# Kernel optimization log

Hardware: AMD Instinct MI355X
Metric: run time of the kernel (lower is better)

## Reference

```python
import math, functools
import jax, jax.numpy as jnp
from jax import lax

D_MODEL = 1024
BATCH = 8
SEQ = 2048
DEPTH = 1
DEC_BATCH = 32
DEC_SEQ = 8
PAST_LEN = 8192
PAGE_SIZE = 128

N_HEADS = 8
N_KV_HEADS = 2
HEAD_DIM = 64
GROUP = N_HEADS // N_KV_HEADS
ATTN_WIDTH = N_HEADS * HEAD_DIM
KV_WIDTH = N_KV_HEADS * HEAD_DIM
ATTN_SCALE = HEAD_DIM ** -0.5
N_IDX_HEADS = 4
IDX_DIM = 64
IDX_SCALE = (IDX_DIM * N_IDX_HEADS) ** -0.5
TOPK_MAX = 256
Q_BLOCK = 128
N_BUCKETS = 32
MAX_DISTANCE = 128
D_CONV = 512
CONV_WIDTH = 3
N_KEYS = 128
N_EXPERTS = N_KEYS * N_KEYS
PEER_HEADS = 8
PEER_KEY_DIM = 128
PEER_HALF = PEER_KEY_DIM // 2
PEER_TOPK_HALF = 16
PEER_TOPK = 16
PEER_BLOCK = 128
DN_ALPHA = (2 * DEPTH) ** 0.25
DN_BETA = (8 * DEPTH) ** -0.25
LN_EPS = 1e-5
MIX_WIDTHS = (ATTN_WIDTH, KV_WIDTH, KV_WIDTH, N_IDX_HEADS * IDX_DIM, N_IDX_HEADS, IDX_DIM,
              D_CONV, D_CONV, D_CONV, D_MODEL, D_MODEL)
D_MIX_IN = sum(MIX_WIDTHS)


def layer_norm(x, g, b):
    xf = x.astype(jnp.float32)
    mu = jnp.mean(xf, axis=-1, keepdims=True)
    var = jnp.mean(jnp.square(xf - mu), axis=-1, keepdims=True)
    return ((xf - mu) * lax.rsqrt(var + LN_EPS)).astype(x.dtype) * g + b


def split_columns(proj):
    parts, start = [], 0
    for w in MIX_WIDTHS:
        parts.append(proj[..., start:start + w])
        start += w
    return parts


def t5_bucket(dist):
    n = jnp.maximum(dist, 0)
    max_exact = N_BUCKETS // 2
    nf = jnp.maximum(n, 1).astype(jnp.float32)
    large = max_exact + (jnp.log(nf / max_exact) / math.log(MAX_DISTANCE / max_exact)
                         * (N_BUCKETS - max_exact)).astype(jnp.int32)
    large = jnp.minimum(large, N_BUCKETS - 1)
    return jnp.where(n < max_exact, n, large)


def indexer_scores(qi, wi, ki, q_pos, k_pos):
    dots = jnp.einsum('bqhd,bld->bqhl', qi, ki).astype(jnp.float32)
    s = jnp.einsum('bqhl,bqh->bql', jax.nn.relu(dots), wi.astype(jnp.float32)) * IDX_SCALE
    mask = k_pos[None, :] <= q_pos[:, None]
    return jnp.where(mask[None], s, -jnp.inf)


def sparse_attend(q, kg, vg, q_pos, sel, rel_bias):
    logits = jnp.einsum('bqgrd,bqkgd->bqgrk', q, kg).astype(jnp.float32) * ATTN_SCALE
    dist = q_pos[None, :, None] - sel
    bias = rel_bias[t5_bucket(dist)]
    bias = bias.reshape(*sel.shape, N_KV_HEADS, GROUP).transpose(0, 1, 3, 4, 2)
    logits = jnp.where((dist >= 0)[:, :, None, None, :], logits + bias.astype(jnp.float32), -jnp.inf)
    p = jax.nn.softmax(logits, axis=-1).astype(vg.dtype)
    o = jnp.einsum('bqgrk,bqkgd->bqgrd', p, vg)
    return o.reshape(o.shape[0], o.shape[1], ATTN_WIDTH)


def attn_prompt(q, k, v, qi, wi, ki, rel_bias):
    B, S = q.shape[0], q.shape[1]
    n_sel = min(TOPK_MAX, S // 4)
    nblk = S // Q_BLOCK
    k_pos = jnp.arange(S)

    def block(args):
        qb, qib, wib, q_pos = args
        scores = indexer_scores(qib, wib, ki, q_pos, k_pos)
        _, sel = lax.top_k(scores, n_sel)
        kg = jax.vmap(lambda kk, ii: kk[ii])(k, sel)
        vg = jax.vmap(lambda vv, ii: vv[ii])(v, sel)
        return sparse_attend(qb, kg, vg, q_pos, sel, rel_bias)

    def to_blocks(a):
        return jnp.swapaxes(a.reshape(B, nblk, Q_BLOCK, *a.shape[2:]), 0, 1)

    pos = jnp.arange(S).reshape(nblk, Q_BLOCK)
    out = lax.map(block, (to_blocks(q), to_blocks(qi), to_blocks(wi), pos))
    return jnp.swapaxes(out, 0, 1).reshape(B, S, ATTN_WIDTH)


def gather_paged(pool, page_table, new_rows, sel):
    B, T, K = sel.shape
    past = page_table.shape[1] * PAGE_SIZE
    is_past = sel < past
    p = jnp.minimum(sel, past - 1)
    phys = jnp.take_along_axis(page_table, (p // PAGE_SIZE).reshape(B, T * K), axis=1).reshape(B, T, K)
    from_past = pool[phys, p % PAGE_SIZE]
    j = jnp.clip(sel - past, 0, new_rows.shape[1] - 1)
    from_new = jax.vmap(lambda n, i: n[i])(new_rows, j)
    return jnp.where(is_past[..., None, None], from_past, from_new)


def attn_sample(q, k_new, v_new, qi, wi, ki_new, cache_k, cache_v, cache_ki, page_table, rel_bias):
    B, T = q.shape[0], q.shape[1]
    past = page_table.shape[1] * PAGE_SIZE
    L = past + T
    n_sel = min(TOPK_MAX, L // 4)
    ki_past = cache_ki[page_table].reshape(B, past, IDX_DIM)
    ki_all = jnp.concatenate([ki_past, ki_new], axis=1)
    q_pos = past + jnp.arange(T)
    scores = indexer_scores(qi, wi, ki_all, q_pos, jnp.arange(L))
    _, sel = lax.top_k(scores, n_sel)
    kg = gather_paged(cache_k, page_table, k_new, sel)
    vg = gather_paged(cache_v, page_table, v_new, sel)
    return sparse_attend(q, kg, vg, q_pos, sel, rel_bias)


def short_conv(bg, cg, xin, prev, conv_w, conv_b):
    u = cg * xin
    up = jnp.concatenate([prev, u], axis=1)
    T = u.shape[1]
    y = conv_b + sum(up[:, j:j + T] * conv_w[j] for j in range(CONV_WIDTH))
    return bg * y, up[:, up.shape[1] - (CONV_WIDTH - 1):]


def peer_ffn(h, wq, k1, k2, u_tab, v_tab):
    lead = h.shape[:-1]
    hf = h.reshape(-1, D_MODEL)
    n = hf.shape[0]
    hf = jnp.pad(hf, ((0, (-n) % PEER_BLOCK), (0, 0)))

    def block(hb):
        q = (hb @ wq).reshape(-1, PEER_HEADS, 2, PEER_HALF)
        s1 = jnp.einsum('nhd,kd->nhk', q[:, :, 0], k1).astype(jnp.float32)
        s2 = jnp.einsum('nhd,kd->nhk', q[:, :, 1], k2).astype(jnp.float32)
        v1, i1 = lax.top_k(s1, PEER_TOPK_HALF)
        v2, i2 = lax.top_k(s2, PEER_TOPK_HALF)
        cand = (v1[..., :, None] + v2[..., None, :]).reshape(*v1.shape[:-1], -1)
        cidx = (i1[..., :, None] * N_KEYS + i2[..., None, :]).reshape(*i1.shape[:-1], -1)
        sv, si = lax.top_k(cand, PEER_TOPK)
        eidx = jnp.take_along_axis(cidx, si, axis=-1)
        g = jax.nn.softmax(sv, axis=-1)
        a = jnp.einsum('nd,nhkd->nhk', hb, u_tab[eidx])
        act = (jax.nn.gelu(a.astype(jnp.float32)) * g).astype(hb.dtype)
        return jnp.einsum('nhk,nhkd->nd', act, v_tab[eidx])

    out = lax.map(block, hf.reshape(-1, PEER_BLOCK, D_MODEL))
    return out.reshape(-1, D_MODEL)[:n].reshape(*lead, D_MODEL)


def decoder_layer(x, c, prev_conv, attn_fn, w_ada, b_ada, w_in, conv_w, conv_b, w_o_attn, w_o_conv,
                  w_out, ln1_g, ln1_b, ln2_g, ln2_b, peer_wq, peer_k1, peer_k2, peer_u, peer_v):
    B, T = x.shape[0], x.shape[1]
    mod = (c @ w_ada + b_ada)[:, None, :]
    sh1, sc1, g1, sh2, sc2, g2 = jnp.split(mod, 6, axis=-1)
    h = x * (1 + sc1) + sh1
    q, k, v, qi, wi, ki, bg, cg, xin, ga, gb = split_columns(h @ w_in)
    q = q.reshape(B, T, N_KV_HEADS, GROUP, HEAD_DIM)
    k = k.reshape(B, T, N_KV_HEADS, HEAD_DIM)
    v = v.reshape(B, T, N_KV_HEADS, HEAD_DIM)
    qi = qi.reshape(B, T, N_IDX_HEADS, IDX_DIM)
    o_attn = attn_fn(q, k, v, qi, wi, ki)
    o_conv, conv_state = short_conv(bg, cg, xin, prev_conv, conv_w, conv_b)
    merged = jax.nn.sigmoid(ga) * (o_attn @ w_o_attn) + jax.nn.sigmoid(gb) * (o_conv @ w_o_conv)
    x = layer_norm(DN_ALPHA * x + g1 * (merged @ w_out), ln1_g, ln1_b)
    h2 = x * (1 + sc2) + sh2
    x = layer_norm(DN_ALPHA * x + g2 * peer_ffn(h2, peer_wq, peer_k1, peer_k2, peer_u, peer_v), ln2_g, ln2_b)
    return x, k, v, ki, conv_state


def setup_inputs(seed: int = 0) -> dict:
    key = jax.random.key(seed)
    ks = jax.random.split(key, 32)
    f32 = jnp.float32

    def nrm(k, shape, s=1.0):
        return jax.random.normal(k, shape, f32) * s

    n_pages = PAST_LEN // PAGE_SIZE
    n_used = DEC_BATCH * n_pages
    n_pool = n_used + max(1, n_used // 4)
    page_table = jax.random.permutation(ks[0], n_pool)[:n_used].reshape(DEC_BATCH, n_pages).astype(jnp.int32)
    return {
        "x_prompt": nrm(ks[1], (BATCH, SEQ, D_MODEL)),
        "x_sample": nrm(ks[2], (DEC_BATCH, DEC_SEQ, D_MODEL)),
        "c_prompt": nrm(ks[3], (BATCH, D_MODEL)),
        "c_sample": nrm(ks[4], (DEC_BATCH, D_MODEL)),
        "cache_k": nrm(ks[5], (DEPTH, n_pool, PAGE_SIZE, N_KV_HEADS, HEAD_DIM)),
        "cache_v": nrm(ks[6], (DEPTH, n_pool, PAGE_SIZE, N_KV_HEADS, HEAD_DIM)),
        "cache_kidx": nrm(ks[7], (DEPTH, n_pool, PAGE_SIZE, IDX_DIM)),
        "state_conv": nrm(ks[8], (DEPTH, DEC_BATCH, CONV_WIDTH - 1, D_CONV)),
        "page_table": page_table,
        "rel_bias": nrm(ks[9], (N_BUCKETS, N_HEADS), 0.5),
        "w_ada": nrm(ks[10], (DEPTH, D_MODEL, 6 * D_MODEL), 0.5 * D_MODEL ** -0.5),
        "b_ada": nrm(ks[11], (DEPTH, 6 * D_MODEL), 0.01),
        "w_in": nrm(ks[12], (DEPTH, D_MODEL, D_MIX_IN), D_MODEL ** -0.5),
        "conv_w": nrm(ks[13], (DEPTH, CONV_WIDTH, D_CONV), CONV_WIDTH ** -0.5),
        "conv_b": nrm(ks[14], (DEPTH, D_CONV), 0.01),
        "w_o_attn": nrm(ks[15], (DEPTH, ATTN_WIDTH, D_MODEL), DN_BETA * ATTN_WIDTH ** -0.5),
        "w_o_conv": nrm(ks[16], (DEPTH, D_CONV, D_MODEL), DN_BETA * D_CONV ** -0.5),
        "w_out": nrm(ks[17], (DEPTH, D_MODEL, D_MODEL), DN_BETA * D_MODEL ** -0.5),
        "ln1_g": 1.0 + nrm(ks[18], (DEPTH, D_MODEL), 0.02),
        "ln1_b": nrm(ks[19], (DEPTH, D_MODEL), 0.02),
        "ln2_g": 1.0 + nrm(ks[20], (DEPTH, D_MODEL), 0.02),
        "ln2_b": nrm(ks[21], (DEPTH, D_MODEL), 0.02),
        "peer_wq": nrm(ks[22], (DEPTH, D_MODEL, PEER_HEADS * PEER_KEY_DIM), D_MODEL ** -0.5),
        "peer_k1": nrm(ks[23], (DEPTH, N_KEYS, PEER_HALF), PEER_HALF ** -0.5),
        "peer_k2": nrm(ks[24], (DEPTH, N_KEYS, PEER_HALF), PEER_HALF ** -0.5),
        "peer_u": nrm(ks[25], (DEPTH, N_EXPERTS, D_MODEL), D_MODEL ** -0.5),
        "peer_v": nrm(ks[26], (DEPTH, N_EXPERTS, D_MODEL), DN_BETA * (PEER_HEADS * PEER_TOPK) ** -0.5),
    }


def reference(x_prompt, x_sample, c_prompt, c_sample, cache_k, cache_v, cache_kidx, state_conv, page_table,
              rel_bias, w_ada, b_ada, w_in, conv_w, conv_b, w_o_attn, w_o_conv, w_out, ln1_g, ln1_b,
              ln2_g, ln2_b, peer_wq, peer_k1, peer_k2, peer_u, peer_v):
    xp, xs = x_prompt, x_sample
    kp_l, vp_l, kip_l, cp_l, ks_l, vs_l, kis_l, cs_l = [], [], [], [], [], [], [], []
    for l in range(DEPTH):
        lw = (w_ada[l], b_ada[l], w_in[l], conv_w[l], conv_b[l], w_o_attn[l], w_o_conv[l], w_out[l],
              ln1_g[l], ln1_b[l], ln2_g[l], ln2_b[l], peer_wq[l], peer_k1[l], peer_k2[l], peer_u[l], peer_v[l])
        prev0 = jnp.zeros((xp.shape[0], CONV_WIDTH - 1, D_CONV), xp.dtype)
        fn_p = functools.partial(attn_prompt, rel_bias=rel_bias)
# ... rest of the reference not shown
```

## Files before the change

kernel.hip:

```cpp
#include <hip/hip_runtime.h>
#include <cstdio>
#include <cstdint>

#ifndef N_LAUNCHES
#define N_LAUNCHES 1
#endif

typedef unsigned short bf16_t;
typedef short bf16x8 __attribute__((ext_vector_type(8)));
typedef float f32x4 __attribute__((ext_vector_type(4)));
typedef float f32x16 __attribute__((ext_vector_type(16)));
typedef unsigned u32x4 __attribute__((ext_vector_type(4)));
typedef unsigned u32x2 __attribute__((ext_vector_type(2)));
#define LAS __attribute__((address_space(3)))

constexpr int D = 1024, NB_P = 8, SEQ = 2048, NB_S = 32, TS = 8, PAST = 8192, PAGE = 128, NPAGES = 64;
constexpr int NTP = NB_P * SEQ;
constexpr int NTS = NB_S * TS;
constexpr int NT = NTP + NTS;
constexpr int NMIX = 4676, NMIXP = 4736;
constexpr int C_Q = 0, C_K = 512, C_V = 640, C_QI = 768, C_KI = 1024, C_BG = 1088, C_CG = 1600, C_XIN = 2112, C_GA = 2624, C_GB = 3648, C_WI = 4672;
constexpr int NSEL = 256;
constexpr float ATTN_SCALE = 0.125f, IDX_SCALE = 0.0625f;
constexpr float DN_ALPHA = 1.189207115002721f, LN_EPS = 1e-5f;
// ... 1196 lines not shown
            for (int d = 0; d < 3; ++d) { const int mm = (m - d >= 0) ? m - d : 0; n_cg[d] = *(const u32x4*)(F.PROJ + (size_t)mm * NMIXP + C_CG + c0); n_xi[d] = *(const u32x4*)(F.PROJ + (size_t)mm * NMIXP + C_XIN + c0); }
            n_bg = *(const u32x4*)(F.PROJ + (size_t)m * NMIXP + C_BG + c0);
        };
        { const int m = F.bid * 8 + F.wave; fetch(m < NT ? m : 0); }
        for (int m = F.bid * 8 + F.wave; m < NT; m += stride) {
            u32x4 cg[3], xi[3]; const u32x4 bg = n_bg;
#pragma unroll
            for (int d = 0; d < 3; ++d) { cg[d] = n_cg[d]; xi[d] = n_xi[d]; }
            fetch(m + stride < NT ? m + stride : m);
            int t, T_, bsm; if (m < NTP) { t = m & 2047; T_ = SEQ; bsm = m >> 11; } else { t = (m - NTP) & 7; T_ = TS; bsm = (m - NTP) >> 3; }
            float u[3][8];
#pragma unroll
            for (int d = 0; d < 3; ++d) {
                if (t - d >= 0) {
#pragma unroll
                    for (int e = 0; e < 4; ++e) { u[d][2 * e] = bflo(cg[d][e]) * bflo(xi[d][e]); u[d][2 * e + 1] = bfhi(cg[d][e]) * bfhi(xi[d][e]); }
                } else if (m >= NTP) {
                    const float* pv = F.state_conv + ((size_t)bsm * 2 + (2 + t - d)) * 512 + c0;
#pragma unroll
                    for (int e = 0; e < 8; ++e) u[d][e] = pv[e];
                } else {
#pragma unroll
                    for (int e = 0; e < 8; ++e) u[d][e] = 0.f;
                }
            }
            float y[8];
#pragma unroll
            for (int e = 0; e < 8; ++e) {
                const float yy = cbv[e] + cw0[e] * u[2][e] + cw1[e] * u[1][e] + cw2[e] * u[0][e];
                const float bgv = (e & 1) ? bfhi(bg[e >> 1]) : bflo(bg[e >> 1]);
                y[e] = bgv * yy;
            }
            *(u32x4*)(F.OCONV + (size_t)m * 512 + c0) = (u32x4){cvt_pk_bf16(y[0], y[1]), cvt_pk_bf16(y[2], y[3]), cvt_pk_bf16(y[4], y[5]), cvt_pk_bf16(y[6], y[7])};
            if (t >= T_ - 2) {
                float* o = (m < NTP ? F.out + O_CP : F.out + O_CS) + ((size_t)bsm * 2 + (t - (T_ - 2))) * 512 + c0;
                const int rowi = (m < NTP) ? bsm * 2 + (t - (T_ - 2)) : 2 * NB_P + bsm * 2 + (t - (T_ - 2));
                const float* cx = (const float*)(F.ws + WS_CGX) + (size_t)rowi * 1024 + c0;
                const f32x4 ca = *(const f32x4*)cx, cb2 = *(const f32x4*)(cx + 4), xa = *(const f32x4*)(cx + 512), xb = *(const f32x4*)(cx + 516);
                *(f32x4*)o = ca * xa; *(f32x4*)(o + 4) = cb2 * xb;
            }
        }
    }
}

#define P5_EPI(A1, A2) { \
            const f32x4 va = ACC4(A1), vc = ACC4(A2); \
            const u32x2 ga = *(const u32x2*)(F.PROJ + (size_t)m * NMIXP + C_GA + n), gb = *(const u32x2*)(F.PROJ + (size_t)m * NMIXP + C_GB + n); \
            f32x4 o; \
            o[0] = sigmoidf_(bflo(ga[0])) * va[0] + sigmoidf_(bflo(gb[0])) * vc[0]; \
            o[1] = sigmoidf_(bfhi(ga[0])) * va[1] + sigmoidf_(bfhi(gb[0])) * vc[1]; \
            o[2] = sigmoidf_(bflo(ga[1])) * va[2] + sigmoidf_(bflo(gb[1])) * vc[2]; \
            o[3] = sigmoidf_(bfhi(ga[1])) * va[3] + sigmoidf_(bfhi(gb[1])) * vc[3]; \
            *(u32x2*)(F.MERGED + (size_t)m * D + n) = pk4(o); }
struct P5aBody {
    const Frame* Fp;
    __device__ __forceinline__ void operator()(int m, int n, const f32x4 v) const { *(u32x2*)(Fp->MERGED + (size_t)m * D + n) = pk4(v); }
};
struct P5bBody {
    const Frame* Fp;
    __device__ __forceinline__ void operator()(int m, int n, const f32x4 v) const {
        const Frame& F = *Fp;
        const u32x2 ga = *(const u32x2*)(F.PROJ + (size_t)m * NMIXP + C_GA + n), gb = *(const u32x2*)(F.PROJ + (size_t)m * NMIXP + C_GB + n);
        const u32x2 pa = *(const u32x2*)(F.MERGED + (size_t)m * D + n);
        const f32x4 o = (f32x4){sigmoidf_(bflo(ga[0])) * bflo(pa[0]) + sigmoidf_(bflo(gb[0])) * v[0], sigmoidf_(bfhi(ga[0])) * bfhi(pa[0]) + sigmoidf_(bfhi(gb[0])) * v[1],
                                sigmoidf_(bflo(ga[1])) * bflo(pa[1]) + sigmoidf_(bflo(gb[1])) * v[2], sigmoidf_(bfhi(ga[1])) * bfhi(pa[1]) + sigmoidf_(bfhi(gb[1])) * v[3]};
        *(u32x2*)(F.MERGED + (size_t)m * D + n) = pk4(o);
    }
};
__device__ __forceinline__ void p5_gemm_merge(const Frame& F) {
    {
        pg8::StaticOrder S; S.init(NTP, D, F.G, F.bid);
        { pg8::Gemm g{F.OATT, F.WOA, NTP, D, 512}; pg8::EpiRC<P5aBody> E{P5aBody{&F}}; pg8::gemm_phase<pg8::EpiRC<P5aBody>, pg8::StaticOrder, true, true>(F.lds, g, S, E); }
        asm volatile("s_waitcnt vmcnt(0)" ::: "memory"); __syncthreads();
        { pg8::Gemm g{F.OCONV, F.WOC, NTP, D, 512}; pg8::EpiRC<P5bBody> E{P5bBody{&F}}; pg8::gemm_phase<pg8::EpiRC<P5bBody>, pg8::StaticOrder, true, true>(F.lds, g, S, E); }
    }
    for (int sl = F.bid; sl < NTS / 8 * (D / BN); sl += F.G) {
        const int m0 = NTP + (sl >> 3) * 8, n0 = (sl & 7) * BN;
        f32x16 s1[1][1], s2[1][1];
        gemm_slice8(F, s1, F.OATT, 512, F.WOA, 512, 512, m0, n0);
        gemm_slice8(F, s2, F.OCONV, 512, F.WOC, 512, 512, m0, n0);
        SLICE_EPI_LOOP(P5_EPI(s1, s2))
    }
}
#define P6_EPI(A1) { \
            const f32x4 v = ACC4(A1); \
            const f32x4 xv = *(const f32x4*)(x_row(F, m) + n); \
            const f32x4 g1 = *(const f32x4*)(F.MOD + (size_t)mod_row(m) * 6144 + 2048 + n); \
            *(f32x4*)(F.T1 + (size_t)m * D + n) = xv * DN_ALPHA + g1 * v; }
struct P6Body {
    const Frame* Fp;
    __device__ __forceinline__ void operator()(int m, int n, const f32x4 v) const {
        const Frame& F = *Fp;
        const f32x4 xv = *(const f32x4*)(F.x_p + (size_t)m * D + n);
        const f32x4 g1 = *(const f32x4*)(F.MOD + (size_t)(m >> 11) * 6144 + 2048 + n);
        *(f32x4*)(F.T1 + (size_t)m * D + n) = xv * DN_ALPHA + g1 * v;
    }
};
__device__ __forceinline__ void p6_gemm_out(const Frame& F) {
    {
        pg8::Gemm g{F.MERGED, F.WOUT, NTP, D, D}; pg8::StaticOrder S; S.init(NTP, D, F.G, F.bid);
        pg8::EpiRC<P6Body> E{P6Body{&F}}; pg8::gemm_phase<pg8::EpiRC<P6Body>, pg8::StaticOrder, true, true>(F.lds, g, S, E);
    }
    for (int sl = F.bid; sl < NTS / 8 * (D / BN); sl += F.G) {
        const int m0 = NTP + (sl >> 3) * 8, n0 = (sl & 7) * BN;
        f32x16 s1[1][1];
        gemm_slice8(F, s1, F.MERGED, D, F.WOUT, D, D, m0, n0);
        SLICE_EPI_LOOP(P6_EPI(s1))
    }
}
__device__ __forceinline__ void p7_ln1(const Frame& F) {
    f32x4 lg[4], lb[4];
#pragma unroll
    for (int i = 0; i < 4; ++i) { const int e = (i >> 1) * 512 + F.lane * 8 + (i & 1) * 4; lg[i] = *(const f32x4*)(F.ln1_g + e); lb[i] = *(const f32x4*)(F.ln1_b + e); }
    const int stride = F.G * 8;
    f32x4 vn[4], scn[4], shn[4];
    {
        const int m = F.bid * 8 + F.wave; const float* mr = F.MOD + (size_t)mod_row(m < NT ? m : 0) * 6144;
#pragma unroll
        for (int i = 0; i < 4; ++i) { const int e = (i >> 1) * 512 + F.lane * 8 + (i & 1) * 4; vn[i] = *(const f32x4*)(F.T1 + (size_t)(m < NT ? m : 0) * D + e); scn[i] = *(const f32x4*)(mr + 4096 + e); shn[i] = *(const f32x4*)(mr + 3072 + e); }
    }
    for (int m = F.bid * 8 + F.wave; m < NT; m += stride) {
        float* tr = F.T1 + (size_t)m * D;
        f32x4 v[4], sc2[4], sh2[4]; float s = 0.f;
#pragma unroll
        for (int i = 0; i < 4; ++i) { v[i] = vn[i]; sc2[i] = scn[i]; sh2[i] = shn[i]; s += v[i][0] + v[i][1] + v[i][2] + v[i][3]; }
        {
            const int mn = (m + stride < NT) ? m + stride : m; const float* mrn = F.MOD + (size_t)mod_row(mn) * 6144;
#pragma unroll
            for (int i = 0; i < 4; ++i) { const int e = (i >> 1) * 512 + F.lane * 8 + (i & 1) * 4; vn[i] = *(const f32x4*)(F.T1 + (size_t)mn * D + e); scn[i] = *(const f32x4*)(mrn + 4096 + e); shn[i] = *(const f32x4*)(mrn + 3072 + e); }
        }
        const float mean = wave_sum(s) * (1.f / D);
        float q = 0.f;
#pragma unroll
        for (int i = 0; i < 4; ++i) { v[i] = v[i] - mean; q += v[i][0] * v[i][0] + v[i][1] * v[i][1] + v[i][2] * v[i][2] + v[i][3] * v[i][3]; }
        const float rstd = rsqrtf(wave_sum(q) * (1.f / D) + LN_EPS);
        f32x4 hv[2][2];
#pragma unroll
        for (int hlf = 0; hlf < 2; ++hlf) {
            const int e = hlf * 512 + F.lane * 8;
            f32x4 a = v[2 * hlf] * rstd * lg[2 * hlf] + lb[2 * hlf];
            f32x4 b = v[2 * hlf + 1] * rstd * lg[2 * hlf + 1] + lb[2 * hlf + 1];
            *(f32x4*)(tr + e) = a; *(f32x4*)(tr + e + 4) = b;
            const f32x4 ha = a * (sc2[2 * hlf] + 1.f) + sh2[2 * hlf];
            const f32x4 hb = b * (sc2[2 * hlf + 1] + 1.f) + sh2[2 * hlf + 1];
            *(u32x4*)(F.H2 + (size_t)m * D + e) = (u32x4){cvt_pk_bf16(ha[0], ha[1]), cvt_pk_bf16(ha[2], ha[3]), cvt_pk_bf16(hb[0], hb[1]), cvt_pk_bf16(hb[2], hb[3])};
            hv[hlf][0] = ha; hv[hlf][1] = hb;
        }
        float am = 0.f;
#pragma unroll
        for (int i = 0; i < 2; ++i)
#pragma unroll
            for (int j = 0; j < 2; ++j)
#pragma unroll
                for (int e = 0; e < 4; ++e) am = fmaxf(am, fabsf(hv[i][j][e]));
        am = wave_max(am);
        const float sc = am > 0.f ? 224.f / am : 1.f;
#pragma unroll
        for (int hlf = 0; hlf < 2; ++hlf) {
            int w0 = 0, w1 = 0;
            w0 = __builtin_amdgcn_cvt_pk_fp8_f32(hv[hlf][0][0] * sc, hv[hlf][0][1] * sc, w0, false); w0 = __builtin_amdgcn_cvt_pk_fp8_f32(hv[hlf][0][2] * sc, hv[hlf][0][3] * sc, w0, true);
            w1 = __builtin_amdgcn_cvt_pk_fp8_f32(hv[hlf][1][0] * sc, hv[hlf][1][1] * sc, w1, false); w1 = __builtin_amdgcn_cvt_pk_fp8_f32(hv[hlf][1][2] * sc, hv[hlf][1][3] * sc, w1, true);
            *(u32x2*)(F.ws + WS_H8 + (size_t)m * D + hlf * 512 + F.lane * 8) = (u32x2){(unsigned)w0, (unsigned)w1};
        }
        if (F.lane == 0) ((float*)(F.ws + WS_SH))[m] = am > 0.f ? am * (1.f / 224.f) : 1.f;
    }
}
struct P8Body {
    const Frame* Fp;
    __device__ __forceinline__ void operator()(int m, int n, const f32x4 v) const { *(u32x2*)(Fp->QP + (size_t)m * D + n) = pk4(v); }
};
__device__ __forceinline__ void p8_gemm_q(const Frame& F) {
    {
        pg8::Gemm g{F.H2, F.WQ, NTP, D, D}; pg8::StaticOrder S; S.init(NTP, D, F.G, F.bid);
        pg8::EpiRC<P8Body> E{P8Body{&F}}; pg8::gemm_phase<pg8::EpiRC<P8Body>, pg8::StaticOrder, true, true>(F.lds, g, S, E);
    }
    for (int sl = F.bid; sl < NTS / 8 * (D / BN); sl += F.G) {
        const int m0 = NTP + (sl >> 3) * 8, n0 = (sl & 7) * BN;
        f32x16 s1[1][1];
        gemm_slice8(F, s1, F.H2, D, F.WQ, D, D, m0, n0);
        SLICE_EPI_LOOP({ *(u32x2*)(F.QP + (size_t)m * D + n) = pk4(ACC4(s1)); })
    }
}
__device__ __forceinline__ void p9_row_top16(LAS float* row, LAS float* TV, LAS unsigned char* TI, int slot) {
    float gm[16];
#pragma unroll
    for (int gidx = 0; gidx < 16; ++gidx) {
        float m = row[gidx * 8];
#pragma unroll
        for (int k = 1; k < 8; ++k) m = fmaxf(m, row[gidx * 8 + k]);
        gm[gidx] = m;
    }
#pragma unroll 1
    for (int p = 0; p < 16; ++p) {
        float best = gm[0]; int bg = 0;
#pragma unroll
        for (int gidx = 1; gidx < 16; ++gidx) { const bool gt = gm[gidx] > best; best = gt ? gm[gidx] : best; bg = gt ? gidx : bg; }
        float v[8];
#pragma unroll
        for (int k = 0; k < 8; ++k) v[k] = row[bg * 8 + k];
        int bk = 7;
#pragma unroll
        for (int k = 6; k >= 0; --k) bk = (v[k] == best) ? k : bk;
        float nm = -INFINITY;
#pragma unroll
        for (int k = 0; k < 8; ++k) nm = fmaxf(nm, (k == bk) ? -INFINITY : v[k]);
        row[bg * 8 + bk] = -INFINITY;
#pragma unroll
        for (int gidx = 0; gidx < 16; ++gidx) gm[gidx] = (gidx == bg) ? nm : gm[gidx];
        TV[slot * 17 + p] = best; TI[slot * 17 + p] = (unsigned char)(bg * 8 + bk);
    }
}
__device__ __forceinline__ void p9_pair_top16(const Frame& F, LAS const float* TV, LAS const unsigned char* TI, int r1, int r2, int tok, int head) {
    float c[16];
    { const float v20 = TV[r2];
#pragma unroll
      for (int i = 0; i < 16; ++i) c[i] = TV[r1 + i] + v20; }
    unsigned long long ptrs = 0ull;
    float sv[16]; int se[16];
#pragma unroll
    for (int p = 0; p < 16; ++p) {
        float best = c[0]; int bi = 0;
#pragma unroll
        for (int i = 1; i < 16; ++i) { const bool gt = c[i] > best; best = gt ? c[i] : best; bi = gt ? i : bi; }
        const int bj = (int)((ptrs >> (4 * bi)) & 15ull);
        sv[p] = best; se[p] = (int)TI[r1 + bi] * 128 + (int)TI[r2 + bj];
        const float nv = (bj < 15) ? TV[r1 + bi] + TV[r2 + bj + 1] : -INFINITY;
        ptrs += (bj < 15) ? (1ull << (4 * bi)) : 0ull;
#pragma unroll
        for (int i = 0; i < 16; ++i) c[i] = (i == bi) ? nv : c[i];
    }
    const float mx0 = sv[0]; float den = 0.f;
#pragma unroll
    for (int p = 0; p < 16; ++p) { sv[p] = __expf(sv[p] - mx0); den += sv[p]; }
    const float dinv = 1.f / den;
    int* eo = F.EIDX + (size_t)tok * NEXP_SEL + head * 16; float* go = F.GW + (size_t)tok * NEXP_SEL + head * 16;
#pragma unroll
    for (int p = 0; p < 16; ++p) { eo[p] = se[p]; go[p] = sv[p] * dinv; }
}
constexpr int PR_ROW = 129, PR_ROWS = 256 + 4;
__device__ __forceinline__ void p9_route(const Frame& F) {
    LAS float* SC = (LAS float*)F.lds;
    LAS float* TV = (LAS float*)(F.lds + PR_ROWS * PR_ROW * 4);
    LAS unsigned char* TI = (LAS unsigned char*)(F.lds + PR_ROWS * PR_ROW * 4 + PR_ROWS * 17 * 4);
    const int lane = F.lane, r = lane & 31, h = lane >> 5;
    const int nunits = (NTP / 32) * 2;
    int k = 0;
    for (int it = F.bid; it < nunits; it += F.G, ++k) {
        const int tok0 = (it >> 1) * 32, hg = it & 1;
        const int ts = NTP + F.bid + F.G * (k >> 2), kh = k & 3;
        const bool has_s = ts < NT;
        __syncthreads();
        {
            const int head = hg * 4 + (F.wave >> 1), half = F.wave & 1;
            const bf16_t* KK = half ? F.K2 : F.K1;
            bf16x8 Bq[4], Bs[4];
#pragma unroll
            for (int s = 0; s < 4; ++s) Bq[s] = *(const bf16x8*)(F.QP + (size_t)(tok0 + r) * D + head * 128 + half * 64 + s * 16 + h * 8);
            const bool swave = has_s && F.wave < 4;
            if (swave) {
#pragma unroll
                for (int s = 0; s < 4; ++s) Bs[s] = *(const bf16x8*)(F.QP + (size_t)ts * D + (2 * kh + (F.wave >> 1)) * 128 + half * 64 + s * 16 + h * 8);
            }
#pragma unroll
            for (int kt = 0; kt < 4; ++kt) {
                f32x16 c, cs;
#pragma unroll
                for (int e = 0; e < 16; ++e) { c[e] = 0.f; cs[e] = 0.f; }
#pragma unroll
                for (int s = 0; s < 4; ++s) {
                    const bf16x8 Ak = *(const bf16x8*)(KK + (size_t)(kt * 32 + r) * 64 + s * 16 + h * 8);
                    c = __builtin_amdgcn_mfma_f32_32x32x16_bf16(Ak, Bq[s], c, 0, 0, 0);
                    if (swave) cs = __builtin_amdgcn_mfma_f32_32x32x16_bf16(Ak, Bs[s], cs, 0, 0, 0);
                }
#pragma unroll
                for (int e = 0; e < 16; ++e) { const int key = kt * 32 + (e & 3) + 8 * (e >> 2) + 4 * h; SC[(r * 8 + F.wave) * PR_ROW + key] = c[e]; }
                if (swave && r == 0) {
#pragma unroll
                    for (int e = 0; e < 16; ++e) { const int key = kt * 32 + (e & 3) + 8 * (e >> 2) + 4 * h; SC[(256 + F.wave) * PR_ROW + key] = cs[e]; }
                }
            }
        }
        __syncthreads();
        if (F.tid < 256 || (has_s && F.tid < 260)) p9_row_top16(SC + F.tid * PR_ROW, TV, TI, F.tid);
        __syncthreads();
        if (F.tid < 128) {
            const int tk = F.tid >> 2, hs = F.tid & 3;
            const int r1 = (tk * 8 + hs * 2) * 17;
            p9_pair_top16(F, TV, TI, r1, r1 + 17, tok0 + tk, hg * 4 + hs);
        } else if (has_s && F.tid < 130) {
            const int hs = F.tid - 128;
            const int r1 = (256 + hs * 2) * 17;
            p9_pair_top16(F, TV, TI, r1, r1 + 17, ts, 2 * kh + hs);
        }
    }
}

constexpr int TPW = 65, PAIRS_MAX = 9 * 128, PK = 4;
constexpr int P10_HROW = 1024 + 64;
constexpr int P10_H = 0;
constexpr int P10_SH = 32 * P10_HROW;
constexpr int P10_HIST = P10_SH + 128;
constexpr int P10_LIST = P10_HIST + 8 * 128 * 4;
typedef int i32x8 __attribute__((ext_vector_type(8)));
__device__ __forceinline__ void p10_peer(const Frame& F) {
    const int lane = F.lane, w = F.wave;
    unsigned char* ws = F.ws;
    const unsigned char* PU8 = ws + WS_PU8; const unsigned char* PV8 = ws + WS_PV8;
    const float* SU = (const float*)(ws + WS_SU); const float* SV = (const float*)(ws + WS_SV);
    const unsigned char* H8 = ws + WS_H8; const float* SH = (const float*)(ws + WS_SH);
  for (int blk = F.bid; blk < NT / TPW; blk += F.G) {
    const int tok0 = blk * TPW;
    LAS unsigned* hist = (LAS unsigned*)(F.lds + P10_HIST) + w * 128;
    LAS float* SHl = (LAS float*)(F.lds + P10_SH);
    LAS unsigned* SE = (LAS unsigned*)(F.lds + P10_LIST) + w * 1024; LAS float* SG = (LAS float*)(SE + 512);
    const int ntok = (w == 0) ? 9 : 8;
    const int r16 = lane & 15, q4 = lane >> 4;
#pragma unroll 1
    for (int pass = 0; pass < 3; ++pass) {
        const int kbase = pass * PK, nk = (ntok - kbase < PK) ? (ntok - kbase > 0 ? ntok - kbase : 0) : PK, npairs = nk * 128;
        __syncthreads();
        for (int c = F.tid; c < 32 * 64; c += NTHREADS) {
            const int row = c >> 6, tl = 32 * pass + row;
            if (tl < TPW) *(LAS u32x4*)(F.lds + P10_H + row * P10_HROW + (c & 63) * 16) = *(const u32x4*)(H8 + (size_t)(tok0 + tl) * D + (size_t)(c & 63) * 16);
        }
        if (F.tid < 32 && 32 * pass + F.tid < TPW) SHl[F.tid] = SH[tok0 + 32 * pass + F.tid];
        __syncthreads();
        if (nk <= 0) continue;
        hist[lane] = 0u; hist[lane + 64] = 0u;
        int ex[8];
#pragma unroll
        for (int i = 0; i < 8; ++i) {
            const int p = lane + 64 * i;
            ex[i] = -1;
            if (p < npairs) { ex[i] = F.EIDX[(size_t)(tok0 + w + 8 * (kbase + (p >> 7))) * NEXP_SEL + (p & 127)]; atomicAdd((unsigned*)&hist[ex[i] >> 7], 1u); }
        }
        {
            const unsigned c0 = hist[2 * lane], c1 = hist[2 * lane + 1];
            unsigned incl = c0 + c1;
#pragma unroll
            for (int o = 1; o < 64; o <<= 1) { const unsigned t = __shfl_up(incl, o); if (lane >= o) incl += t; }
            const unsigned excl = incl - (c0 + c1);
            hist[2 * lane] = excl; hist[2 * lane + 1] = excl + c0;
        }
#pragma unroll
        for (int i = 0; i < 8; ++i) {
            const int p = lane + 64 * i;
            if (p < npairs) {
                const unsigned pos = atomicAdd((unsigned*)&hist[ex[i] >> 7], 1u);
                SE[pos] = (unsigned)ex[i] | ((unsigned)(p >> 7) << 14);
                SG[pos] = F.GW[(size_t)(tok0 + w + 8 * (kbase + (p >> 7))) * NEXP_SEL + (p & 127)];
            }
        }
        asm volatile("s_waitcnt vmcnt(0) lgkmcnt(0)" ::: "memory");
        __builtin_amdgcn_wave_barrier();
        f32x4 acc[16];
#pragma unroll
        for (int c = 0; c < 16; ++c) acc[c] = (f32x4){0.f, 0.f, 0.f, 0.f};
        const int ngr = npairs >> 4;
        const unsigned char* up = PU8 + q4 * 16;
        const int voff = lane * 8;
        u32x4 U[8]; u32x2 V[16]; float suv = 0.f, svv = 0.f;
#pragma unroll
        for (int t = 0; t < 8; ++t) U[t] = (u32x4){0u, 0u, 0u, 0u};
#pragma unroll
        for (int k = 0; k < 16; ++k) V[k] = (u32x2){0u, 0u};
#define P10_LOAD_U(WR) { const int er_ = (WR) & 16383; const unsigned char* ua_ = up + (size_t)er_ * 512; const float* sa_ = SU + er_; const float* sb_ = SV + er_; \
            asm volatile("global_load_dwordx4 %0, %1, off" : "+v"(U[0]) : "v"(ua_)); \
            asm volatile("global_load_dwordx4 %0, %1, off offset:64" : "+v"(U[1]) : "v"(ua_)); \
            asm volatile("global_load_dwordx4 %0, %1, off offset:128" : "+v"(U[2]) : "v"(ua_)); \
            asm volatile("global_load_dwordx4 %0, %1, off offset:192" : "+v"(U[3]) : "v"(ua_)); \
            asm volatile("global_load_dwordx4 %0, %1, off offset:256" : "+v"(U[4]) : "v"(ua_)); \
            asm volatile("global_load_dwordx4 %0, %1, off offset:320" : "+v"(U[5]) : "v"(ua_)); \
            asm volatile("global_load_dwordx4 %0, %1, off offset:384" : "+v"(U[6]) : "v"(ua_)); \
            asm volatile("global_load_dwordx4 %0, %1, off offset:448" : "+v"(U[7]) : "v"(ua_)); \
            asm volatile("global_load_dword %0, %1, off" : "+v"(suv) : "v"(sa_)); \
            asm volatile("global_load_dword %0, %1, off" : "+v"(svv) : "v"(sb_)); }
#define P10_LOAD_V(K, WR) { const unsigned char* ra_ = PV8 + (size_t)(__builtin_amdgcn_readlane((WR), (K)) & 16383) * 512; \
            asm volatile("global_load_dwordx2 %0, %1, %2" : "+v"(V[K]) : "v"(voff), "s"(ra_)); }
        int wr = (int)SE[r16]; float gr = SG[r16];
        P10_LOAD_U(wr)
        P10_LOAD_V(0, wr) P10_LOAD_V(1, wr) P10_LOAD_V(2, wr) P10_LOAD_V(3, wr) P10_LOAD_V(4, wr) P10_LOAD_V(5, wr) P10_LOAD_V(6, wr) P10_LOAD_V(7, wr)
        P10_LOAD_V(8, wr) P10_LOAD_V(9, wr) P10_LOAD_V(10, wr) P10_LOAD_V(11, wr) P10_LOAD_V(12, wr) P10_LOAD_V(13, wr) P10_LOAD_V(14, wr) P10_LOAD_V(15, wr)
#pragma unroll 1
        for (int gi = 0; gi < ngr; ++gi) {
            const int gn = (gi + 1 < ngr) ? gi + 1 : 0;
            const int wrn = (int)SE[gn * 16 + r16]; const float grn = SG[gn * 16 + r16];
            const int sr = wr >> 14;
            LAS const unsigned char* hr = F.lds + P10_H + (w + 8 * sr) * P10_HROW + q4 * 16;
            const float shv = SHl[w + 8 * sr];
            asm volatile("s_waitcnt vmcnt(16)" : "+v"(U[0]), "+v"(U[1]), "+v"(U[2]), "+v"(U[3]), "+v"(U[4]), "+v"(U[5]), "+v"(U[6]), "+v"(U[7]), "+v"(suv), "+v"(svv));
            f32x4 C0 = {0.f, 0.f, 0.f, 0.f}, C1 = {0.f, 0.f, 0.f, 0.f};
#pragma unroll
            for (int t = 0; t < 8; ++t) {
                const u32x4 h0 = *(LAS const u32x4*)(hr + t * 128), h1 = *(LAS const u32x4*)(hr + t * 128 + 64);
                const i32x8 Aop = {(int)h0[0], (int)h0[1], (int)h0[2], (int)h0[3], (int)h1[0], (int)h1[1], (int)h1[2], (int)h1[3]};
                const i32x8 Bop = {(int)U[t][0], (int)U[t][1], (int)U[t][2], (int)U[t][3], 0, 0, 0, 0};
                if (t & 1) C1 = __builtin_amdgcn_mfma_scale_f32_16x16x128_f8f6f4(Aop, Bop, C1, 0, 4, 0, 0x7f7f7f7f, 0, 0x7f7f7f7f);
                else       C0 = __builtin_amdgcn_mfma_scale_f32_16x16x128_f8f6f4(Aop, Bop, C0, 0, 4, 0, 0x7f7f7f7f, 0, 0x7f7f7f7f);
            }
            C0 = C0 + C1;
            const int rsel = lane & 3;
            const float dv = (rsel == 0 ? C0[0] : (rsel == 1 ? C0[1] : (rsel == 2 ? C0[2] : C0[3]))) * (suv * shv);
            const int actv = __float_as_int(gelu_tanh(dv) * (gr * svv));
            P10_LOAD_U(wrn)
#define P10_VSTEP(J) { const f32x2_t tv = __builtin_amdgcn_cvt_scalef32_pk_f32_fp4(vv[(J) >> 2], 1.0f, (J) & 3); \
                       acc[2 * (J)] = __builtin_amdgcn_mfma_f32_4x4x1f32(aw, tv[0], acc[2 * (J)], 0, 0, 0); \
                       acc[2 * (J) + 1] = __builtin_amdgcn_mfma_f32_4x4x1f32(aw, tv[1], acc[2 * (J) + 1], 0, 0, 0); }
#define P10_VPAIR(K) { const float actk = __int_as_float(__builtin_amdgcn_readlane(actv, 16 * ((K) >> 2) + (K))); \
                       const int slot = __builtin_amdgcn_readlane(wr, (K)) >> 14; \
                       const float aw = (slot == (lane & 3)) ? actk : 0.f; \
                       asm volatile("s_waitcnt vmcnt(25)" : "+v"(V[K])); \
                       const u32x2 vv = V[K]; \
                       P10_VSTEP(0) P10_VSTEP(1) P10_VSTEP(2) P10_VSTEP(3) P10_VSTEP(4) P10_VSTEP(5) P10_VSTEP(6) P10_VSTEP(7) \
                       P10_LOAD_V(K, wrn) }
            P10_VPAIR(0) P10_VPAIR(1) P10_VPAIR(2) P10_VPAIR(3) P10_VPAIR(4) P10_VPAIR(5) P10_VPAIR(6) P10_VPAIR(7)
            P10_VPAIR(8) P10_VPAIR(9) P10_VPAIR(10) P10_VPAIR(11) P10_VPAIR(12) P10_VPAIR(13) P10_VPAIR(14) P10_VPAIR(15)
#undef P10_VPAIR
#undef P10_VSTEP
            wr = wrn; gr = grn;
        }
        asm volatile("s_waitcnt vmcnt(0)" : "+v"(U[0]), "+v"(U[1]), "+v"(U[2]), "+v"(U[3]), "+v"(U[4]), "+v"(U[5]), "+v"(U[6]), "+v"(U[7]), "+v"(suv), "+v"(svv),
                     "+v"(V[0]), "+v"(V[1]), "+v"(V[2]), "+v"(V[3]), "+v"(V[4]), "+v"(V[5]), "+v"(V[6]), "+v"(V[7]),
                     "+v"(V[8]), "+v"(V[9]), "+v"(V[10]), "+v"(V[11]), "+v"(V[12]), "+v"(V[13]), "+v"(V[14]), "+v"(V[15]));
#undef P10_LOAD_U
#undef P10_LOAD_V
        float x1v[PK][16];
#pragma unroll
        for (int k = 0; k < PK; ++k) {
            const int m = tok0 + w + 8 * (kbase + (k < nk ? k : 0));
#pragma unroll
            for (int c = 0; c < 16; ++c) x1v[k][c] = F.T1[(size_t)m * D + c * 64 + lane];
        }
#pragma unroll
        for (int k = 0; k < PK; ++k) {
            if (k >= nk) continue;
            const int m = tok0 + w + 8 * (kbase + k);
            const float* mr = F.MOD + (size_t)mod_row(m) * 6144 + 5120;
            float tv[16]; float s = 0.f;
#pragma unroll
            for (int c = 0; c < 16; ++c) { const float t = x1v[k][c] * DN_ALPHA + mr[c * 64 + lane] * acc[c][k]; tv[c] = t; s += t; }
            const float mean = wave_sum(s) * (1.f / D);
            float q = 0.f;
#pragma unroll
            for (int c = 0; c < 16; ++c) { tv[c] -= mean; q += tv[c] * tv[c]; }
            const float rstd = rsqrtf(wave_sum(q) * (1.f / D) + LN_EPS);
            float* yo = (m < NTP) ? F.out + O_YP + (size_t)m * D : F.out + O_YS + (size_t)(m - NTP) * D;
#pragma unroll
            for (int c = 0; c < 16; ++c) yo[c * 64 + lane] = tv[c] * rstd * F.ln2_g[c * 64 + lane] + F.ln2_b[c * 64 + lane];
        }
    }
  }
}

constexpr int N_PHASES = 11;
__global__ void __launch_bounds__(NTHREADS, 2) fwd_kernel(Args args) {
    extern __shared__ __attribute__((aligned(16))) unsigned char lds_raw[];
    Frame F;
    F.lds = (LAS unsigned char*)lds_raw;
    F.tid = threadIdx.x; F.lane = F.tid & 63; F.wave = __builtin_amdgcn_readfirstlane(F.tid >> 6); F.G = gridDim.x; F.bid = blockIdx.x;
    F.x_p = (const float*)args.in[0]; F.x_s = (const float*)args.in[1]; F.c_p = (const float*)args.in[2]; F.c_s = (const float*)args.in[3];
    F.cache_k = (const float*)args.in[4]; F.cache_v = (const float*)args.in[5]; F.cache_ki = (const float*)args.in[6]; F.state_conv = (const float*)args.in[7];
    F.page_table = (const int*)args.in[8]; F.rel_bias = (const float*)args.in[9]; F.w_ada = (const float*)args.in[10]; F.b_ada = (const float*)args.in[11];
    F.w_in = (const float*)args.in[12]; F.conv_w = (const float*)args.in[13]; F.conv_b = (const float*)args.in[14]; F.w_o_attn = (const float*)args.in[15];
    F.w_o_conv = (const float*)args.in[16]; F.w_out = (const float*)args.in[17]; F.ln1_g = (const float*)args.in[18]; F.ln1_b = (const float*)args.in[19];
    F.ln2_g = (const float*)args.in[20]; F.ln2_b = (const float*)args.in[21]; F.peer_wq = (const float*)args.in[22]; F.peer_k1 = (const float*)args.in[23];
    F.peer_k2 = (const float*)args.in[24]; F.peer_u = (const float*)args.in[25]; F.peer_v = (const float*)args.in[26];
    F.out = args.out;
    unsigned char* ws = args.ws; F.ws = ws;
    F.MOD = (float*)(ws + WS_MOD); F.WIN = (bf16_t*)(ws + WS_WIN); F.WOA = (bf16_t*)(ws + WS_WOA); F.WOC = (bf16_t*)(ws + WS_WOC);
    F.WOUT = (bf16_t*)(ws + WS_WOUT); F.WQ = (bf16_t*)(ws + WS_WQ); F.K1 = (bf16_t*)(ws + WS_K1); F.K2 = (bf16_t*)(ws + WS_K2);
    F.PU = (bf16_t*)(ws + WS_PU); F.PV = (bf16_t*)(ws + WS_PV); F.H1 = (bf16_t*)(ws + WS_H1); F.PROJ = (bf16_t*)(ws + WS_PROJ);
    F.WI = (float*)(ws + WS_WI); F.SEL = (int*)(ws + WS_SEL); F.OATT = (bf16_t*)(ws + WS_OATT); F.OCONV = (bf16_t*)(ws + WS_OCONV);
    F.MERGED = (bf16_t*)(ws + WS_MERGED); F.T1 = (float*)(ws + WS_T1); F.H2 = (bf16_t*)(ws + WS_H2); F.QP = (bf16_t*)(ws + WS_QP);
    F.EIDX = (int*)(ws + WS_EIDX); F.GW = (float*)(ws + WS_GW);
    volatile LAS unsigned* misc = (volatile LAS unsigned*)(F.lds + LDS_MISC);
    if (F.tid < 16) misc[F.tid] = 0u;
    __syncthreads();
    XcdBarrier bar; bar.bar = (unsigned*)(ws + WS_CTL); bar.x = 0; bar.st = misc;
    const int lo = args.ph_lo, hi = args.ph_hi;
    if (hi - lo > 1) bar = xcd_barrier_post((unsigned*)(ws + WS_CTL), misc);
#define IN(k) (lo <= (k) && (k) < hi)
#define SEAM(k) do { if (IN(k) && IN((k) + 1)) xcd_barrier(bar); } while (0)
    if (IN(0)) p0_prologue(F);       SEAM(0);
    if (IN(1)) p1_modulate(F);       SEAM(1);
    if (IN(2)) p2_gemm_in(F);        SEAM(2);
    if (IN(3)) p3_index(F);          SEAM(3);
    if (IN(4)) p4_attention(F);      SEAM(4);
    if (IN(5)) p5_gemm_merge(F);     SEAM(5);
    if (IN(6)) p6_gemm_out(F);       SEAM(6);
    if (IN(7)) p7_ln1(F);            SEAM(7);
    if (IN(8)) p8_gemm_q(F);         SEAM(8);
    if (IN(9)) p9_route(F);          SEAM(9);
    if (IN(10)) p10_peer(F);
#undef IN
#undef SEAM
}

extern "C" void kernel_launch(void* const* d_in, const int* in_sizes, int n_in, void* d_out, int out_size, void* d_ws, size_t ws_size, hipStream_t stream) {
    static int grid = 0;
    if (grid == 0) {
        if (n_in != 27 || (size_t)out_size != O_END || ws_size < WS_END) { fprintf(stderr, "kernel_launch: unexpected shapes (n_in %d out %d ws %zu)\n", n_in, out_size, ws_size); grid = -1; return; }
        int dev = 0, cus = 0;
        if (hipGetDevice(&dev) != hipSuccess || hipDeviceGetAttribute(&cus, hipDeviceAttributeMultiprocessorCount, dev) != hipSuccess) { grid = -1; return; }
        if (hipFuncSetAttribute((const void*)fwd_kernel, hipFuncAttributeMaxDynamicSharedMemorySize, LDS_BYTES) != hipSuccess) { fprintf(stderr, "kernel_launch: hipFuncSetAttribute failed\n"); grid = -1; return; }
        (void)hipGetLastError();
        grid = cus < 256 ? cus : 256;
    }
    if (grid < 0) return;
    (void)hipMemsetAsync((char*)d_ws + WS_CTL, 0, CTL_ZERO_BYTES, stream);
    Args a{};
    for (int i = 0; i < 27; ++i) a.in[i] = d_in[i];
    a.out = (float*)d_out; a.ws = (unsigned char*)d_ws;
#if N_LAUNCHES == 1
    a.ph_lo = 0; a.ph_hi = N_PHASES;
    hipLaunchKernelGGL(fwd_kernel, dim3(grid), dim3(NTHREADS), LDS_BYTES, stream, a);
#else
    for (int p = 0; p < N_PHASES; ++p) { a.ph_lo = p; a.ph_hi = p + 1; hipLaunchKernelGGL(fwd_kernel, dim3(grid), dim3(NTHREADS), LDS_BYTES, stream, a); }
#endif
}
```

Before: 1.359 ms.

## Drop expert sort in PEER and use bf16 4x4x4 MFMA for down-projection

```diff
diff --git a/kernel.hip b/kernel.hip
--- a/kernel.hip
+++ b/kernel.hip
@@ -1522,6 +1522,9 @@
 constexpr int P10_HIST = P10_SH + 128;
 constexpr int P10_LIST = P10_HIST + 8 * 128 * 4;
 typedef int i32x8 __attribute__((ext_vector_type(8)));
+typedef __bf16 bf16x2v __attribute__((ext_vector_type(2)));
+typedef short s16x4 __attribute__((ext_vector_type(4)));
+__device__ __forceinline__ unsigned bf2u(bf16x2v v) { unsigned r; __builtin_memcpy(&r, &v, 4); return r; }
 __device__ __forceinline__ void p10_peer(const Frame& F) {
     const int lane = F.lane, w = F.wave;
     unsigned char* ws = F.ws;
@@ -1530,7 +1533,6 @@
     const unsigned char* H8 = ws + WS_H8; const float* SH = (const float*)(ws + WS_SH);
   for (int blk = F.bid; blk < NT / TPW; blk += F.G) {
     const int tok0 = blk * TPW;
-    LAS unsigned* hist = (LAS unsigned*)(F.lds + P10_HIST) + w * 128;
     LAS float* SHl = (LAS float*)(F.lds + P10_SH);
     LAS unsigned* SE = (LAS unsigned*)(F.lds + P10_LIST) + w * 1024; LAS float* SG = (LAS float*)(SE + 512);
     const int ntok = (w == 0) ? 9 : 8;
@@ -1546,39 +1548,26 @@
         if (F.tid < 32 && 32 * pass + F.tid < TPW) SHl[F.tid] = SH[tok0 + 32 * pass + F.tid];
         __syncthreads();
         if (nk <= 0) continue;
-        hist[lane] = 0u; hist[lane + 64] = 0u;
-        int ex[8];
-#pragma unroll
-        for (int i = 0; i < 8; ++i) {
-            const int p = lane + 64 * i;
-            ex[i] = -1;
-            if (p < npairs) { ex[i] = F.EIDX[(size_t)(tok0 + w + 8 * (kbase + (p >> 7))) * NEXP_SEL + (p & 127)]; atomicAdd((unsigned*)&hist[ex[i] >> 7], 1u); }
-        }
-        {
-            const unsigned c0 = hist[2 * lane], c1 = hist[2 * lane + 1];
-            unsigned incl = c0 + c1;
-#pragma unroll
-            for (int o = 1; o < 64; o <<= 1) { const unsigned t = __shfl_up(incl, o); if (lane >= o) incl += t; }
-            const unsigned excl = incl - (c0 + c1);
-            hist[2 * lane] = excl; hist[2 * lane + 1] = excl + c0;
-        }
 #pragma unroll
         for (int i = 0; i < 8; ++i) {
             const int p = lane + 64 * i;
             if (p < npairs) {
-                const unsigned pos = atomicAdd((unsigned*)&hist[ex[i] >> 7], 1u);
-                SE[pos] = (unsigned)ex[i] | ((unsigned)(p >> 7) << 14);
-                SG[pos] = F.GW[(size_t)(tok0 + w + 8 * (kbase + (p >> 7))) * NEXP_SEL + (p & 127)];
+                const size_t gi_ = (size_t)(tok0 + w + 8 * (kbase + (p >> 7))) * NEXP_SEL + (p & 127);
+                SE[p] = (unsigned)F.EIDX[gi_]; SG[p] = F.GW[gi_];
             }
         }
         asm volatile("s_waitcnt vmcnt(0) lgkmcnt(0)" ::: "memory");
         __builtin_amdgcn_wave_barrier();
-        f32x4 acc[16];
-#pragma unroll
-        for (int c = 0; c < 16; ++c) acc[c] = (f32x4){0.f, 0.f, 0.f, 0.f};
+        f32x4 acc[4][4];
+#pragma unroll
+        for (int k = 0; k < 4; ++k)
+#pragma unroll
+            for (int q = 0; q < 4; ++q) acc[k][q] = (f32x4){0.f, 0.f, 0.f, 0.f};
         const int ngr = npairs >> 4;
         const unsigned char* up = PU8 + q4 * 16;
         const int voff = lane * 8;
+        const unsigned am0 = (lane & 3) == 0 ? 0x0000ffffu : ((lane & 3) == 1 ? 0xffff0000u : 0u);
+        const unsigned am1 = (lane & 3) == 2 ? 0x0000ffffu : ((lane & 3) == 3 ? 0xffff0000u : 0u);
         u32x4 U[8]; u32x2 V[16]; float suv = 0.f, svv = 0.f;
 #pragma unroll
         for (int t = 0; t < 8; ++t) U[t] = (u32x4){0u, 0u, 0u, 0u};
@@ -1601,44 +1590,51 @@
         P10_LOAD_U(wr)
         P10_LOAD_V(0, wr) P10_LOAD_V(1, wr) P10_LOAD_V(2, wr) P10_LOAD_V(3, wr) P10_LOAD_V(4, wr) P10_LOAD_V(5, wr) P10_LOAD_V(6, wr) P10_LOAD_V(7, wr)
         P10_LOAD_V(8, wr) P10_LOAD_V(9, wr) P10_LOAD_V(10, wr) P10_LOAD_V(11, wr) P10_LOAD_V(12, wr) P10_LOAD_V(13, wr) P10_LOAD_V(14, wr) P10_LOAD_V(15, wr)
-#pragma unroll 1
-        for (int gi = 0; gi < ngr; ++gi) {
-            const int gn = (gi + 1 < ngr) ? gi + 1 : 0;
-            const int wrn = (int)SE[gn * 16 + r16]; const float grn = SG[gn * 16 + r16];
-            const int sr = wr >> 14;
-            LAS const unsigned char* hr = F.lds + P10_H + (w + 8 * sr) * P10_HROW + q4 * 16;
-            const float shv = SHl[w + 8 * sr];
-            asm volatile("s_waitcnt vmcnt(16)" : "+v"(U[0]), "+v"(U[1]), "+v"(U[2]), "+v"(U[3]), "+v"(U[4]), "+v"(U[5]), "+v"(U[6]), "+v"(U[7]), "+v"(suv), "+v"(svv));
-            f32x4 C0 = {0.f, 0.f, 0.f, 0.f}, C1 = {0.f, 0.f, 0.f, 0.f};
-#pragma unroll
-            for (int t = 0; t < 8; ++t) {
-                const u32x4 h0 = *(LAS const u32x4*)(hr + t * 128), h1 = *(LAS const u32x4*)(hr + t * 128 + 64);
-                const i32x8 Aop = {(int)h0[0], (int)h0[1], (int)h0[2], (int)h0[3], (int)h1[0], (int)h1[1], (int)h1[2], (int)h1[3]};
-                const i32x8 Bop = {(int)U[t][0], (int)U[t][1], (int)U[t][2], (int)U[t][3], 0, 0, 0, 0};
-                if (t & 1) C1 = __builtin_amdgcn_mfma_scale_f32_16x16x128_f8f6f4(Aop, Bop, C1, 0, 4, 0, 0x7f7f7f7f, 0, 0x7f7f7f7f);
-                else       C0 = __builtin_amdgcn_mfma_scale_f32_16x16x128_f8f6f4(Aop, Bop, C0, 0, 4, 0, 0x7f7f7f7f, 0, 0x7f7f7f7f);
-            }
-            C0 = C0 + C1;
-            const int rsel = lane & 3;
-            const float dv = (rsel == 0 ? C0[0] : (rsel == 1 ? C0[1] : (rsel == 2 ? C0[2] : C0[3]))) * (suv * shv);
-            const int actv = __float_as_int(gelu_tanh(dv) * (gr * svv));
-            P10_LOAD_U(wrn)
-#define P10_VSTEP(J) { const f32x2_t tv = __builtin_amdgcn_cvt_scalef32_pk_f32_fp4(vv[(J) >> 2], 1.0f, (J) & 3); \
-                       acc[2 * (J)] = __builtin_amdgcn_mfma_f32_4x4x1f32(aw, tv[0], acc[2 * (J)], 0, 0, 0); \
-                       acc[2 * (J) + 1] = __builtin_amdgcn_mfma_f32_4x4x1f32(aw, tv[1], acc[2 * (J) + 1], 0, 0, 0); }
+#define P10_VQ(Q) { const unsigned b0_ = bf2u(__builtin_amdgcn_cvt_scalef32_pk_bf16_fp4(vv[(Q) >> 1], 1.0f, 2 * ((Q) & 1))); \
+                    const unsigned b1_ = bf2u(__builtin_amdgcn_cvt_scalef32_pk_bf16_fp4(vv[(Q) >> 1], 1.0f, 2 * ((Q) & 1) + 1)); \
+                    const u32x2 bb_ = {b0_, b1_}; s16x4 Bop_; __builtin_memcpy(&Bop_, &bb_, 8); \
+                    acc[slot][Q] = __builtin_amdgcn_mfma_f32_4x4x4bf16_1k(Aop, Bop_, acc[slot][Q], 0, 0, 0); }
 #define P10_VPAIR(K) { const float actk = __int_as_float(__builtin_amdgcn_readlane(actv, 16 * ((K) >> 2) + (K))); \
-                       const int slot = __builtin_amdgcn_readlane(wr, (K)) >> 14; \
-                       const float aw = (slot == (lane & 3)) ? actk : 0.f; \
+                       const unsigned wb_ = cvt_pk_bf16(actk, actk); \
+                       const u32x2 ab_ = {wb_ & am0, wb_ & am1}; s16x4 Aop; __builtin_memcpy(&Aop, &ab_, 8); \
                        asm volatile("s_waitcnt vmcnt(25)" : "+v"(V[K])); \
                        const u32x2 vv = V[K]; \
-                       P10_VSTEP(0) P10_VSTEP(1) P10_VSTEP(2) P10_VSTEP(3) P10_VSTEP(4) P10_VSTEP(5) P10_VSTEP(6) P10_VSTEP(7) \
+                       P10_VQ(0) P10_VQ(1) P10_VQ(2) P10_VQ(3) \
                        P10_LOAD_V(K, wrn) }
-            P10_VPAIR(0) P10_VPAIR(1) P10_VPAIR(2) P10_VPAIR(3) P10_VPAIR(4) P10_VPAIR(5) P10_VPAIR(6) P10_VPAIR(7)
-            P10_VPAIR(8) P10_VPAIR(9) P10_VPAIR(10) P10_VPAIR(11) P10_VPAIR(12) P10_VPAIR(13) P10_VPAIR(14) P10_VPAIR(15)
+#pragma unroll
+        for (int slot = 0; slot < 4; ++slot) {
+            if (slot >= nk) continue;
+            LAS const unsigned char* hr0 = F.lds + P10_H + (w + 8 * slot) * P10_HROW + q4 * 16;
+            const float shv = SHl[w + 8 * slot];
+#pragma unroll 1
+            for (int g8 = 0; g8 < 8; ++g8) {
+                const int gi = slot * 8 + g8;
+                const int gn = (gi + 1 < ngr) ? gi + 1 : 0;
+                const int wrn = (int)SE[gn * 16 + r16]; const float grn = SG[gn * 16 + r16];
+                LAS const unsigned char* hr = hr0;
+                asm volatile("" : "+v"(hr));
+                asm volatile("s_waitcnt vmcnt(16)" : "+v"(U[0]), "+v"(U[1]), "+v"(U[2]), "+v"(U[3]), "+v"(U[4]), "+v"(U[5]), "+v"(U[6]), "+v"(U[7]), "+v"(suv), "+v"(svv));
+                f32x4 C0 = {0.f, 0.f, 0.f, 0.f}, C1 = {0.f, 0.f, 0.f, 0.f};
+#pragma unroll
+                for (int t = 0; t < 8; ++t) {
+                    const u32x4 h0 = *(LAS const u32x4*)(hr + t * 128), h1 = *(LAS const u32x4*)(hr + t * 128 + 64);
+                    const i32x8 Aop = {(int)h0[0], (int)h0[1], (int)h0[2], (int)h0[3], (int)h1[0], (int)h1[1], (int)h1[2], (int)h1[3]};
+                    const i32x8 Bop = {(int)U[t][0], (int)U[t][1], (int)U[t][2], (int)U[t][3], 0, 0, 0, 0};
+                    if (t & 1) C1 = __builtin_amdgcn_mfma_scale_f32_16x16x128_f8f6f4(Aop, Bop, C1, 0, 4, 0, 0x7f7f7f7f, 0, 0x7f7f7f7f);
+                    else       C0 = __builtin_amdgcn_mfma_scale_f32_16x16x128_f8f6f4(Aop, Bop, C0, 0, 4, 0, 0x7f7f7f7f, 0, 0x7f7f7f7f);
+                }
+                C0 = C0 + C1;
+                const int rsel = lane & 3;
+                const float dv = (rsel == 0 ? C0[0] : (rsel == 1 ? C0[1] : (rsel == 2 ? C0[2] : C0[3]))) * (suv * shv);
+                const int actv = __float_as_int(gelu_tanh(dv) * (gr * svv));
+                P10_LOAD_U(wrn)
+                P10_VPAIR(0) P10_VPAIR(1) P10_VPAIR(2) P10_VPAIR(3) P10_VPAIR(4) P10_VPAIR(5) P10_VPAIR(6) P10_VPAIR(7)
+                P10_VPAIR(8) P10_VPAIR(9) P10_VPAIR(10) P10_VPAIR(11) P10_VPAIR(12) P10_VPAIR(13) P10_VPAIR(14) P10_VPAIR(15)
+                wr = wrn; gr = grn;
+            }
+        }
 #undef P10_VPAIR
-#undef P10_VSTEP
-            wr = wrn; gr = grn;
-        }
+#undef P10_VQ
         asm volatile("s_waitcnt vmcnt(0)" : "+v"(U[0]), "+v"(U[1]), "+v"(U[2]), "+v"(U[3]), "+v"(U[4]), "+v"(U[5]), "+v"(U[6]), "+v"(U[7]), "+v"(suv), "+v"(svv),
                      "+v"(V[0]), "+v"(V[1]), "+v"(V[2]), "+v"(V[3]), "+v"(V[4]), "+v"(V[5]), "+v"(V[6]), "+v"(V[7]),
                      "+v"(V[8]), "+v"(V[9]), "+v"(V[10]), "+v"(V[11]), "+v"(V[12]), "+v"(V[13]), "+v"(V[14]), "+v"(V[15]));
@@ -1658,7 +1654,7 @@
             const float* mr = F.MOD + (size_t)mod_row(m) * 6144 + 5120;
             float tv[16]; float s = 0.f;
 #pragma unroll
-            for (int c = 0; c < 16; ++c) { const float t = x1v[k][c] * DN_ALPHA + mr[c * 64 + lane] * acc[c][k]; tv[c] = t; s += t; }
+            for (int c = 0; c < 16; ++c) { const float t = x1v[k][c] * DN_ALPHA + mr[c * 64 + lane] * acc[k][c >> 2][c & 3]; tv[c] = t; s += t; }
             const float mean = wave_sum(s) * (1.f / D);
             float q = 0.f;
 #pragma unroll
```

Measured after the change: 1.229 ms. 1.11x faster.
